# Optimization experiments

Hardware: AMD Instinct MI355X
Metric: run time of the kernel (lower is better)

Reference implementation:

```python
"""Hybrid decoder block: parallel mLSTM and GLA token mixers merged by learned per-channel sigmoid gates, followed by a SwiGLU channel mixer.

Inputs:  x (BATCH, SEQ, D_MODEL) float32 plus per-layer parameters (leading DEPTH axis).
Output:  (BATCH, SEQ, D_MODEL) float32.
16 learned meta tokens are prepended (left-aligned into their own leading chunk, preceded by inert
zero padding) and dropped at the end. All mixing is causal.
"""
import jax, jax.numpy as jnp
from jax import lax
import numpy as np

D_MODEL = 1024
BATCH = 1
SEQ = 16384
DEPTH = 1

N_META = 16
CHUNK = 64
EPS = 1e-6
M_HEADS = 4
M_DV = D_MODEL // M_HEADS
M_DQK = M_DV // 2
M_QK = M_HEADS * M_DQK
M_V = M_HEADS * M_DV
CONV_W = 4
F_BIAS = 3.0
G_HEADS = 4
G_DV = D_MODEL // G_HEADS
G_DK = G_DV // 2
G_QK = G_HEADS * G_DK
G_V = G_HEADS * G_DV
G_RANK = 16
G_TAU = 16.0
D_FF = ((8 * D_MODEL + 3 * 256 - 1) // (3 * 256)) * 256
PROJ_WIDTHS = (M_QK, M_QK, M_V, M_HEADS, M_HEADS, M_V, G_QK, G_QK, G_V, G_RANK, G_V, D_MODEL, D_MODEL)
N_PROJ = sum(PROJ_WIDTHS)


def rmsnorm(x, g):
    xf = x.astype(jnp.float32)
    y = xf * lax.rsqrt(jnp.mean(xf * xf, axis=-1, keepdims=True) + EPS)
    return (y * g.astype(jnp.float32)).astype(x.dtype)


def head_rmsnorm(h, g):
    y = h * lax.rsqrt(jnp.mean(h * h, axis=-1, keepdims=True) + EPS)
    return y * g.astype(jnp.float32)


def split_cols(p):
    idx = np.cumsum(np.array(PROJ_WIDTHS))[:-1]
    return jnp.split(p, idx, axis=-1)


def to_chunks(t, n_heads):
    b, tp = t.shape[:2]
    t = t.reshape(b, tp // CHUNK, CHUNK, n_heads, -1)
    return jnp.transpose(t, (0, 3, 1, 2, 4)).astype(jnp.float32)


def from_chunks(t):
    b, h, nc, l, d = t.shape
    return jnp.transpose(t, (0, 2, 3, 1, 4)).reshape(b, nc * l, h, d)


def causal_depthwise_conv(x, w, bias):
    k = w.shape[0]
    y = lax.conv_general_dilated(x, w[:, None, :].astype(x.dtype), window_strides=(1,),
                                 padding=[(k - 1, 0)], dimension_numbers=('NWC', 'WIO', 'NWC'),
                                 feature_group_count=x.shape[-1])
    return y + bias.astype(x.dtype)


def mlstm_chunkwise(q, k, v, logi, logf):
    '''Stabilised mLSTM matrix memory, chunkwise-parallel.
    q,k (B,H,NC,L,dqk); v (B,H,NC,L,dv); logi, logf (B,H,NC,L) float32.
    True state C_t = f_t C_{t-1} + i_t v_t k_t^T, n_t = f_t n_{t-1} + i_t k_t, carried as
    (C~, n~, m) with C = exp(m) C~.  h_t = C~ q / max(|n~ . q|, exp(-m_t)).
    '''
    L = q.shape[3]
    b = jnp.cumsum(logf, axis=-1)
    g = b[..., -1]
    causal = jnp.tril(jnp.ones((L, L), dtype=bool))
    dmat = jnp.where(causal, b[..., :, None] - b[..., None, :] + logi[..., None, :], -jnp.inf)
    wlog = g[..., None] - b + logi

    def step(carry, inp):
        C, n, m = carry
        kc, vc, wc, gc = inp
        m_new = jnp.maximum(gc + m, jnp.max(wc, axis=-1))
        a = jnp.exp(gc + m - m_new)
        w = jnp.exp(wc - m_new[..., None])
        C_new = a[..., None, None] * C + jnp.einsum('bhl,bhlv,bhlk->bhvk', w, vc, kc)
        n_new = a[..., None] * n + jnp.einsum('bhl,bhlk->bhk', w, kc)
        return (C_new, n_new, m_new), (C, n, m)

    bsz, nh, _, _, dqk = q.shape
    dv = v.shape[-1]
    init = (jnp.zeros((bsz, nh, dv, dqk), jnp.float32), jnp.zeros((bsz, nh, dqk), jnp.float32),
            jnp.zeros((bsz, nh), jnp.float32))
    xs = (jnp.moveaxis(k, 2, 0), jnp.moveaxis(v, 2, 0), jnp.moveaxis(wlog, 2, 0), jnp.moveaxis(g, 2, 0))
    _, (Cs, ns, ms) = lax.scan(step, init, xs)
    Cs = jnp.moveaxis(Cs, 0, 2)
    ns = jnp.moveaxis(ns, 0, 2)
    ms = jnp.moveaxis(ms, 0, 2)

    inter_log = b + ms[..., None]
    m_row = jnp.maximum(inter_log, jnp.max(dmat, axis=-1))
    sim = jnp.einsum('bhcjd,bhcsd->bhcjs', q, k)
    wts = jnp.exp(dmat - m_row[..., None]) * sim
    a_inter = jnp.exp(inter_log - m_row)
    num = (a_inter[..., None] * jnp.einsum('bhcvd,bhcjd->bhcjv', Cs, q)
           + jnp.einsum('bhcjs,bhcsv->bhcjv', wts, v))
    den = a_inter * jnp.einsum('bhcd,bhcjd->bhcj', ns, q) + jnp.sum(wts, axis=-1)
    return num / jnp.maximum(jnp.abs(den), jnp.exp(-m_row))[..., None]


def gla_chunked(q, k, v, loga):
    '''Gated linear attention: S_t = diag(alpha_t) S_{t-1} + k_t v_t^T, o_t = S_t^T q_t.
    q,k,loga (B,H,NC,L,dk); v (B,H,NC,L,dv); loga = log alpha <= 0, float32.
    '''
    L = q.shape[3]
    bc = jnp.cumsum(loga, axis=3)
    btot = bc[..., -1, :]
    q_dec = q * jnp.exp(bc)
    k_inv = k * jnp.exp(-bc)
    k_end = k * jnp.exp(btot[..., None, :] - bc)
    causal = jnp.tril(jnp.ones((L, L), dtype=bool))
    att = jnp.where(causal, jnp.einsum('bhcjd,bhcsd->bhcjs', q_dec, k_inv), 0.0)
    intra = jnp.einsum('bhcjs,bhcsv->bhcjv', att, v)

    def step(S, inp):
        ke, vc, bt = inp
        S_new = jnp.exp(bt)[..., None] * S + jnp.einsum('bhlk,bhlv->bhkv', ke, vc)
        return S_new, S

    bsz, nh, _, _, dk = q.shape
    dv = v.shape[-1]
    S0 = jnp.zeros((bsz, nh, dk, dv), jnp.float32)
    _, S_prev = lax.scan(step, S0, (jnp.moveaxis(k_end, 2, 0), jnp.moveaxis(v, 2, 0), jnp.moveaxis(btot, 2, 0)))
    S_prev = jnp.moveaxis(S_prev, 0, 2)
    return intra + jnp.einsum('bhcjk,bhckv->bhcjv', q_dec, S_prev)


def setup_inputs(seed: int = 0) -> dict:
    key = jax.random.key(seed)
    ks = jax.random.split(key, 24)
    f32 = jnp.float32
    nrm = lambda k, shape, s: jax.random.normal(k, shape, f32) * s
    m_gate_b = jnp.stack([nrm(ks[6], (DEPTH, M_HEADS), 0.01),
                          F_BIAS + nrm(ks[7], (DEPTH, M_HEADS), 0.1)], axis=1)
    return {
        'x': nrm(ks[0], (BATCH, SEQ, D_MODEL), 1.0),
        'meta_tokens': nrm(ks[1], (N_META, D_MODEL), 1.0),
        'norm1_g': 1.0 + nrm(ks[2], (DEPTH, D_MODEL), 0.02),
        'w_in': nrm(ks[3], (DEPTH, D_MODEL, N_PROJ), D_MODEL ** -0.5),
        'conv_w': nrm(ks[4], (DEPTH, CONV_W, 2 * M_QK), CONV_W ** -0.5),
        'conv_b': nrm(ks[5], (DEPTH, 2 * M_QK), 0.01),
        'm_gate_b': m_gate_b,
        'g_a2': nrm(ks[8], (DEPTH, G_RANK, G_QK), G_RANK ** -0.5),
        'g_a2_b': nrm(ks[9], (DEPTH, G_QK), 0.01),
        'm_head_g': 1.0 + nrm(ks[10], (DEPTH, M_HEADS, M_DV), 0.02),
        'g_head_g': 1.0 + nrm(ks[11], (DEPTH, G_HEADS, G_DV), 0.02),
        'w_branch_m': nrm(ks[12], (DEPTH, M_V, D_MODEL), M_V ** -0.5),
        'w_branch_g': nrm(ks[13], (DEPTH, G_V, D_MODEL), G_V ** -0.5),
        'w_out': nrm(ks[14], (DEPTH, D_MODEL, D_MODEL), D_MODEL ** -0.5),
        'norm2_g': 1.0 + nrm(ks[15], (DEPTH, D_MODEL), 0.02),
        'w_ff_gate': nrm(ks[16], (DEPTH, D_MODEL, D_FF), D_MODEL ** -0.5),
        'w_ff_up': nrm(ks[17], (DEPTH, D_MODEL, D_FF), D_MODEL ** -0.5),
        'w_ff_down': nrm(ks[18], (DEPTH, D_FF, D_MODEL), D_FF ** -0.5),
        'final_g': 1.0 + nrm(ks[19], (D_MODEL,), 0.02),
    }


def reference(x, meta_tokens, norm1_g, w_in, conv_w, conv_b, m_gate_b, g_a2, g_a2_b, m_head_g, g_head_g,
              w_branch_m, w_branch_g, w_out, norm2_g, w_ff_gate, w_ff_up, w_ff_down, final_g):
    f32 = jnp.float32
    bsz, _, d = x.shape
    dt = x.dtype
    n_pad = CHUNK - N_META
    meta = jnp.broadcast_to(meta_tokens.astype(dt)[None], (bsz, N_META, d))
    h = jnp.concatenate([jnp.zeros((bsz, n_pad, d), dt), meta, x], axis=1)
    tp = h.shape[1]
    valid = (jnp.arange(tp) >= n_pad)[None, :, None]

    for l in range(DEPTH):
        xn = rmsnorm(h, norm1_g[l])
        proj = jnp.where(valid, xn @ w_in[l].astype(dt), 0.0).astype(dt)
        (mq, mk, mv, mi, mf, mo, gq, gk, gv, ga, gr, gate_m, gate_g) = split_cols(proj)

        mqk = jax.nn.silu(causal_depthwise_conv(jnp.concatenate([mq, mk], axis=-1), conv_w[l], conv_b[l]))
        mq, mk = jnp.split(mqk, 2, axis=-1)
        logi = jnp.where(valid, mi.astype(f32) + m_gate_b[l, 0], -jnp.inf)
        logf = jnp.where(valid, jax.nn.log_sigmoid(mf.astype(f32) + m_gate_b[l, 1]), 0.0)
        hm = mlstm_chunkwise(to_chunks(mq, M_HEADS) * (M_DQK ** -0.5), to_chunks(mk, M_HEADS),
                             to_chunks(mv, M_HEADS), to_chunks(logi, M_HEADS)[..., 0],
                             to_chunks(logf, M_HEADS)[..., 0])
        hm = head_rmsnorm(from_chunks(hm), m_head_g[l]) * jax.nn.sigmoid(mo.astype(f32)).reshape(bsz, tp, M_HEADS, M_DV)
        y_m = hm.reshape(bsz, tp, M_V).astype(dt)

        za = ga @ g_a2[l].astype(dt) + g_a2_b[l].astype(dt)
        loga = jnp.where(valid, jax.nn.log_sigmoid(za.astype(f32)) / G_TAU, 0.0)
        hg = gla_chunked(to_chunks(gq, G_HEADS) * (G_DK ** -0.5), to_chunks(gk, G_HEADS),
                         to_chunks(gv, G_HEADS), to_chunks(loga, G_HEADS))
        hg = head_rmsnorm(from_chunks(hg), g_head_g[l]) * jax.nn.silu(gr.astype(f32)).reshape(bsz, tp, G_HEADS, G_DV)
        y_g = hg.reshape(bsz, tp, G_V).astype(dt)

        merged = (jax.nn.sigmoid(gate_m) * (y_m @ w_branch_m[l].astype(dt))
                  + jax.nn.sigmoid(gate_g) * (y_g @ w_branch_g[l].astype(dt)))
        h = h + merged @ w_out[l].astype(dt)

        hn = rmsnorm(h, norm2_g[l])
        ff = jax.nn.silu(hn @ w_ff_gate[l].astype(dt)) * (hn @ w_ff_up[l].astype(dt))
        h = h + ff @ w_ff_down[l].astype(dt)

    out = rmsnorm(h, final_g)
    return out[:, CHUNK:, :]
```

## Files before the change

### kernel.hip

```cpp
#include <hip/hip_runtime.h>
#include <hip/hip_cooperative_groups.h>
#include <cstdio>
#include <cstdint>
namespace cg = cooperative_groups;

#define LAS __attribute__((address_space(3)))
typedef unsigned short bf16_t;
typedef short bf16x8 __attribute__((ext_vector_type(8)));
typedef float f32x4 __attribute__((ext_vector_type(4)));
typedef unsigned u32x4 __attribute__((ext_vector_type(4)));
typedef unsigned u32x2 __attribute__((ext_vector_type(2)));

#ifndef N_LAUNCH_MODE
#define N_LAUNCH_MODE 1
#endif

constexpr int DM = 1024, SEQ = 16384, TP = SEQ + 64, NCH = 257, NPROJ = 8216, DFF = 2816;
constexpr float EPS = 1e-6f;
constexpr float QSCALE = 0.08838834764831845f;
constexpr int NSEG_M = 9, NSEG_G = 7;
__host__ __device__ constexpr int seg_start_b(bool ml, int g) { return ml ? (g * 257 + 4) / 9 : (g * 257 + 3) / 7; }

constexpr size_t MiB = 1u << 20;
constexpr size_t WS_SS1 = 0, WS_SS2 = 65536, WS_BAR = 131072, WS_PCNT = 147456, CTL_ZERO_BYTES = 163840;
// ... 131 lines not shown
        const char* nA = has_next ? (const char*)g.A + (size_t)nxt.pm * tstepA + (size_t)nxt.ks * g.ksA : cA; const char* nB = has_next ? (const char*)g.Bt + (size_t)nxt.pn * tstepB + (size_t)nxt.ks * g.ksB : cB;
        for (int t = 0; t < nt; t += 2) {
            const bool last = (t == nt - 2);
            const char* a1 = cA + (size_t)(t + 1) * kstep;
            const char* a2 = last ? nA : cA + (size_t)(t + 2) * kstep; const char* b2 = last ? nB : cB + (size_t)(t + 2) * kstep;
            const char* a3 = a2 + kstep; const char* b3 = b2 + kstep;
            PG8_LDB(B0, 0, 0); PG8_LDB(B1, 0, 1); PG8_SCHED; PG8_LDA(At, 0, 0); PG8_STAGE(PG8_SA(1, 1), a1 + hstepA, voffA);
            PG8_WAIT_V(8); PG8_WAIT_L(0); PG8_BAR; PG8_MMA(0, 0, At, B0); PG8_MMA(0, 1, At, B1); PG8_BAR; PG8_SCHED;
            PG8_LDA(At, 0, 1); PG8_STAGE(PG8_SB(0, 0), b2, voffB); PG8_STAGE(PG8_SB(0, 1), b2 + hstepB, voffB); PG8_STAGE(PG8_SA(0, 0), a2, voffA);
            PG8_WAIT_V(8); PG8_WAIT_L(0); PG8_BAR; PG8_MMA(1, 0, At, B0); PG8_MMA(1, 1, At, B1); PG8_BAR; PG8_SCHED;
            PG8_LDB(B0, 1, 0); PG8_LDB(B1, 1, 1); PG8_SCHED; PG8_LDA(At, 1, 0); PG8_STAGE(PG8_SA(0, 1), a2 + hstepA, voffA);
            PG8_WAIT_V(8); PG8_WAIT_L(0); PG8_BAR; PG8_MMA(0, 0, At, B0); PG8_MMA(0, 1, At, B1); PG8_BAR; PG8_SCHED;
            PG8_LDA(At, 1, 1); PG8_STAGE(PG8_SB(1, 0), b3, voffB); PG8_STAGE(PG8_SB(1, 1), b3 + hstepB, voffB); PG8_STAGE(PG8_SA(1, 0), a3, voffA);
            PG8_WAIT_V(8); PG8_WAIT_L(0); PG8_BAR; PG8_MMA(1, 0, At, B0); PG8_MMA(1, 1, At, B1); PG8_BAR; PG8_SCHED;
        }
        if (wr == 0) PG8_BAR;
        E(acc, cur, wr, wc, fr, fq);
        if (!has_next) break;
#pragma unroll
        for (int a = 0; a < 2; ++a)
#pragma unroll
            for (int b = 0; b < 2; ++b)
#pragma unroll
                for (int m = 0; m < 4; ++m)
#pragma unroll
                    for (int n = 0; n < 2; ++n) acc[a][b][m][n] = (f32x4){0.f, 0.f, 0.f, 0.f};
        cur = nxt; cA = nA; cB = nB; ++ui;
        if (wr == 1) PG8_BAR;
    }
    PG8_WAIT_V(0);
    PG8_BAR;
#undef PG8_SA
#undef PG8_SB
#undef PG8_STAGE
#undef PG8_LDA
#undef PG8_LDB
#undef PG8_MMA
#undef PG8_WAIT_V
#undef PG8_WAIT_L
#undef PG8_BAR
#undef PG8_SCHED
}

__device__ __forceinline__ u32x4 pack8(const f32x4 v0, const f32x4 v1) { u32x4 w; w.x = cvt_pk_bf16(v0[0], v0[1]); w.y = cvt_pk_bf16(v0[2], v0[3]); w.z = cvt_pk_bf16(v1[0], v1[1]); w.w = cvt_pk_bf16(v1[2], v1[3]); return w; }
__device__ __forceinline__ void unpack8(const u32x4 w, f32x4& v0, f32x4& v1) { v0 = (f32x4){bf_lo(w.x), bf_hi(w.x), bf_lo(w.y), bf_hi(w.y)}; v1 = (f32x4){bf_lo(w.z), bf_hi(w.z), bf_lo(w.w), bf_hi(w.w)}; }

struct EpiQKV {
    bf16_t* rawqk; bf16_t* vbuf;
    __device__ __forceinline__ void operator()(const f32x4 (&acc)[2][2][4][2], const Unit& u, int wr, int wc, int fr, int fq) const {
        int colt = u.pn * BM; bf16_t* base = rawqk; if (colt >= 2048) { base = vbuf; colt -= 2048; }
        const int row0 = 64 + u.pm * BM + wr * 64 + fr, col0 = colt + wc * 32 + 8 * fq;
#pragma unroll
        for (int ai = 0; ai < 2; ++ai)
#pragma unroll
            for (int m = 0; m < 4; ++m) { bf16_t* rowp = base + (size_t)(row0 + ai * HALF + m * 16) * 2048 + col0;
#pragma unroll
                for (int bj = 0; bj < 2; ++bj) *(u32x4*)(rowp + bj * HALF) = pack8(acc[ai][bj][m][0], acc[ai][bj][m][1]); }
    }
};

struct EpiGate {
    bf16_t* H; bf16_t* G2; const float* hss; const float* mg; const float* gg;
    __device__ __forceinline__ void operator()(const f32x4 (&acc)[2][2][4][2], const Unit& u, int wr, int wc, int fr, int fq) const {
        const int row0 = u.pm * BM + wr * 64 + fr;
        if (u.pn >= 8) {
            const int col0 = (u.pn - 8) * BM + wc * 32 + 8 * fq;
#pragma unroll
            for (int ai = 0; ai < 2; ++ai)
#pragma unroll
                for (int m = 0; m < 4; ++m) { bf16_t* rowp = G2 + (size_t)(row0 + ai * HALF + m * 16) * 2048 + col0;
#pragma unroll
                    for (int bj = 0; bj < 2; ++bj) { f32x4 v0 = acc[ai][bj][m][0], v1 = acc[ai][bj][m][1];
#pragma unroll
                        for (int e = 0; e < 4; ++e) { v0[e] = sigmoidf_(v0[e]); v1[e] = sigmoidf_(v1[e]); }
                        *(u32x4*)(rowp + bj * HALF) = pack8(v0, v1); } }
        } else {
            const int br = u.pn >> 2, head = u.pn & 3;
            const float* gain = (br ? gg : mg) + head * 256 + wc * 32 + 8 * fq;
            f32x4 gv[2][2];
#pragma unroll
            for (int bj = 0; bj < 2; ++bj) { gv[bj][0] = *(const f32x4*)(gain + bj * HALF); gv[bj][1] = *(const f32x4*)(gain + bj * HALF + 4); }
            const int col0 = br * 1024 + head * 256 + wc * 32 + 8 * fq;
#pragma unroll
            for (int ai = 0; ai < 2; ++ai)
#pragma unroll
                for (int m = 0; m < 4; ++m) { const int row = row0 + ai * HALF + m * 16;
                    const f32x4 s0 = *(const f32x4*)(hss + (size_t)row * 64 + br * 32 + head * 8), s1 = *(const f32x4*)(hss + (size_t)row * 64 + br * 32 + head * 8 + 4);
                    const float ssum = ((s0[0] + s0[1]) + (s0[2] + s0[3])) + ((s1[0] + s1[1]) + (s1[2] + s1[3]));
                    const float rstd = __builtin_amdgcn_rsqf(ssum * (1.f / 256.f) + EPS);
                    bf16_t* rowp = H + (size_t)row * 2048 + col0;
#pragma unroll
                    for (int bj = 0; bj < 2; ++bj) { f32x4 a0 = acc[ai][bj][m][0], a1 = acc[ai][bj][m][1], h0, h1;
                        unpack8(*(const u32x4*)(rowp + bj * HALF), h0, h1);
#pragma unroll
                        for (int e = 0; e < 4; ++e) { const float g0 = br ? siluf_(a0[e]) : sigmoidf_(a0[e]), g1 = br ? siluf_(a1[e]) : sigmoidf_(a1[e]);
                            h0[e] = h0[e] * rstd * gv[bj][0][e] * g0; h1[e] = h1[e] * rstd * gv[bj][1][e] * g1; }
                        *(u32x4*)(rowp + bj * HALF) = pack8(h0, h1); } }
        }
    }
};

struct EpiMerge {
    bf16_t* MG; const bf16_t* G2;
    __device__ __forceinline__ void operator()(const f32x4 (&acc)[2][2][4][2], const Unit& u, int wr, int wc, int fr, int fq) const {
        const int row0 = u.pm * BM + wr * 64 + fr, col0 = u.pn * BM + wc * 32 + 8 * fq;
#pragma unroll
        for (int ai = 0; ai < 2; ++ai)
#pragma unroll
            for (int m = 0; m < 4; ++m) { const int row = row0 + ai * HALF + m * 16;
                bf16_t* rowp = MG + (size_t)row * 1024 + col0; const bf16_t* gp = G2 + (size_t)row * 2048 + u.ks * 1024 + col0;
#pragma unroll
                for (int bj = 0; bj < 2; ++bj) { f32x4 g0, g1; unpack8(*(const u32x4*)(gp + bj * HALF), g0, g1);
                    f32x4 v0 = acc[ai][bj][m][0] * g0, v1 = acc[ai][bj][m][1] * g1;
                    if (u.ks) { f32x4 p0, p1; unpack8(*(const u32x4*)(rowp + bj * HALF), p0, p1); v0 = v0 + p0; v1 = v1 + p1; }
                    *(u32x4*)(rowp + bj * HALF) = pack8(v0, v1); } }
    }
};

struct EpiResid {
    const float* resid; bf16_t* h1b; float* sumsq;
    __device__ __forceinline__ void operator()(const f32x4 (&acc)[2][2][4][2], const Unit& u, int wr, int wc, int fr, int fq) const {
        const int row0 = u.pm * BM + wr * 64 + fr, col0 = u.pn * BM + wc * 32 + 8 * fq;
#pragma unroll
        for (int ai = 0; ai < 2; ++ai)
#pragma unroll
            for (int m = 0; m < 4; ++m) { const int row = row0 + ai * HALF + m * 16; float ss = 0.f;
#pragma unroll
                for (int bj = 0; bj < 2; ++bj) { const size_t o = (size_t)row * 1024 + col0 + bj * HALF;
                    const f32x4 v0 = *(const f32x4*)(resid + o) + acc[ai][bj][m][0], v1 = *(const f32x4*)(resid + o + 4) + acc[ai][bj][m][1];
                    ss += (v0[0] * v0[0] + v0[1] * v0[1]) + (v0[2] * v0[2] + v0[3] * v0[3]) + (v1[0] * v1[0] + v1[1] * v1[1]) + (v1[2] * v1[2] + v1[3] * v1[3]);
                    *(u32x4*)(h1b + o) = pack8(v0, v1); }
                ss += __shfl_xor(ss, 16); ss += __shfl_xor(ss, 32);
                if (fq == 0) __hip_atomic_fetch_add(sumsq + row, ss, __ATOMIC_RELAXED, __HIP_MEMORY_SCOPE_AGENT); }
    }
};

struct EpiFF {
    bf16_t* FF; const float* sumsq;
    __device__ __forceinline__ void operator()(const f32x4 (&acc)[2][2][4][2], const Unit& u, int wr, int wc, int fr, int fq) const {
        const int row0 = u.pm * BM + wr * 64 + fr, col0 = u.pn * HALF + wc * 32 + 8 * fq;
#pragma unroll
        for (int ai = 0; ai < 2; ++ai)
#pragma unroll
            for (int m = 0; m < 4; ++m) { const int row = row0 + ai * HALF + m * 16;
                const float r = __builtin_amdgcn_rsqf(sumsq[row] * (1.f / 1024.f) + EPS);
                f32x4 v0, v1;
#pragma unroll
                for (int e = 0; e < 4; ++e) { v0[e] = siluf_(r * acc[ai][0][m][0][e]) * (r * acc[ai][1][m][0][e]); v1[e] = siluf_(r * acc[ai][0][m][1][e]) * (r * acc[ai][1][m][1][e]); }
                *(u32x4*)(FF + (size_t)row * DFF + col0) = pack8(v0, v1); }
    }
};

struct EpiFinal {
    float* out; const bf16_t* h1b; const float* fg; float* sumsq; unsigned* cnt;
    __device__ __forceinline__ void operator()(f32x4 (&acc)[2][2][4][2], const Unit& u, int wr, int wc, int fr, int fq) const {
        const int row0 = u.pm * BM + wr * 64 + fr, col0 = u.pn * BM + wc * 32 + 8 * fq;
#pragma unroll
        for (int ai = 0; ai < 2; ++ai)
#pragma unroll
            for (int m = 0; m < 4; ++m) { const int row = row0 + ai * HALF + m * 16; float ss = 0.f;
#pragma unroll
                for (int bj = 0; bj < 2; ++bj) { const size_t o = (size_t)row * 1024 + col0 + bj * HALF;
                    f32x4 r0, r1; unpack8(*(const u32x4*)(h1b + o), r0, r1);
                    const f32x4 v0 = r0 + acc[ai][bj][m][0], v1 = r1 + acc[ai][bj][m][1];
                    acc[ai][bj][m][0] = v0; acc[ai][bj][m][1] = v1;
                    ss += (v0[0] * v0[0] + v0[1] * v0[1]) + (v0[2] * v0[2] + v0[3] * v0[3]) + (v1[0] * v1[0] + v1[1] * v1[1]) + (v1[2] * v1[2] + v1[3] * v1[3]); }
                ss += __shfl_xor(ss, 16); ss += __shfl_xor(ss, 32);
                if (fq == 0) __hip_atomic_fetch_add(sumsq + row, ss, __ATOMIC_RELAXED, __HIP_MEMORY_SCOPE_AGENT); }
        asm volatile("s_waitcnt vmcnt(0)" ::: "memory");
        __syncthreads();
        if (threadIdx.x == 0) {
            __threadfence();
            unsigned* c = cnt + u.pm * 64;
            __hip_atomic_fetch_add(c, 1u, __ATOMIC_RELAXED, __HIP_MEMORY_SCOPE_AGENT);
            unsigned sp = 0;
            while (__hip_atomic_load(c, __ATOMIC_RELAXED, __HIP_MEMORY_SCOPE_AGENT) < 4u) { __builtin_amdgcn_s_sleep(1); if (++sp > (1u << 22)) break; }
            __threadfence();
        }
        __syncthreads();
        f32x4 gv[2][2];
#pragma unroll
        for (int bj = 0; bj < 2; ++bj) { gv[bj][0] = *(const f32x4*)(fg + col0 + bj * HALF); gv[bj][1] = *(const f32x4*)(fg + col0 + bj * HALF + 4); }
#pragma unroll
        for (int ai = 0; ai < 2; ++ai)
#pragma unroll
            for (int m = 0; m < 4; ++m) { const int row = row0 + ai * HALF + m * 16;
                const float ssum = __hip_atomic_load(sumsq + row, __ATOMIC_RELAXED, __HIP_MEMORY_SCOPE_AGENT);
                const float rs = __builtin_amdgcn_rsqf(ssum * (1.f / 1024.f) + EPS);
#pragma unroll
                for (int bj = 0; bj < 2; ++bj) { const size_t o = (size_t)row * 1024 + col0 + bj * HALF;
                    *(f32x4*)(out + o) = acc[ai][bj][m][0] * rs * gv[bj][0]; *(f32x4*)(out + o + 4) = acc[ai][bj][m][1] * rs * gv[bj][1]; } }
    }
};
}


#define XB_TMO      128
#define XB_XCNT(j)  (256  + 64 * (j))
#define XB_XSUB(j)  (1280 + 64 * (j))
#define XB_XGEN(j)  (2304 + 64 * (j))
#define XB_TOP      3328
#define XB_TOPGEN   3392
#define XCD_BAR_WORDS 3456
#define XB_SPIN_CAP (1u << 18)
__device__ __forceinline__ unsigned xb_ld(unsigned* p)              { return __hip_atomic_load(p, __ATOMIC_RELAXED, __HIP_MEMORY_SCOPE_AGENT); }
__device__ __forceinline__ unsigned xb_add(unsigned* p, unsigned v) { return __hip_atomic_fetch_add(p, v, __ATOMIC_RELAXED, __HIP_MEMORY_SCOPE_AGENT); }
__device__ __forceinline__ unsigned xb_xcc_id() { return (unsigned)__builtin_amdgcn_s_getreg((3 << 11) | 20) & 0xFu; }
#define XB_SPIN(cond, bar) do { unsigned _sp = 0; while (cond) { __builtin_amdgcn_s_sleep(1); \
    if ((++_sp & 255u) == 0u) { if (xb_ld(&(bar)[XB_TMO])) break; if (_sp > XB_SPIN_CAP) { atomicAdd(&(bar)[XB_TMO], 1u); break; } } } } while (0)
struct XcdBarrier { unsigned* bar; unsigned x; volatile LAS unsigned* st; };
__device__ __forceinline__ XcdBarrier xcd_barrier_post(unsigned* bar, volatile LAS unsigned* st) {
    XcdBarrier b; b.bar = bar; b.x = xb_xcc_id(); b.st = st;
    if (threadIdx.x == 0) (void)xb_add(&bar[XB_XCNT(b.x)], 1u);
    return b;
}
__device__ __forceinline__ void xcd_barrier_complete(unsigned* bar, unsigned x, unsigned& nloc, unsigned& nx) {
    const unsigned G = gridDim.x * gridDim.y * gridDim.z;
    unsigned sum, cnt, mine, sp = 0u;
    for (;;) {
        sum = 0u; cnt = 0u; mine = 0u;
#pragma unroll
        for (unsigned j = 0; j < 16; ++j) { const unsigned c = xb_ld(&bar[XB_XCNT(j)]); sum += c; cnt += (c > 0u) ? 1u : 0u; mine = (j == x) ? c : mine; }
        if (sum == G) break;
        __builtin_amdgcn_s_sleep(1);
        if ((++sp & 255u) == 0u) { if (xb_ld(&bar[XB_TMO])) break; if (sp > XB_SPIN_CAP) { atomicAdd(&bar[XB_TMO], 1u); break; } }
    }
    nloc = mine > 0u ? mine : 1u; nx = cnt > 0u ? cnt : 1u;
}
__device__ __forceinline__ void xcd_barrier(const XcdBarrier& b) {
    asm volatile("s_waitcnt vmcnt(0)" ::: "memory");
    __syncthreads();
    if (threadIdx.x == 0) {
        unsigned* bar = b.bar;
        __builtin_amdgcn_s_waitcnt(0);
        unsigned nloc = b.st[0], nx = b.st[1];
        if (nloc == 0u) { xcd_barrier_complete(bar, b.x, nloc, nx); b.st[0] = nloc; b.st[1] = nx; }
        const unsigned old = xb_add(&bar[XB_XSUB(b.x)], 1u);
        const unsigned gen = old / nloc;
        if (old + 1u == (gen + 1u) * nloc) {
            __builtin_amdgcn_fence(__ATOMIC_RELEASE, "agent");
            asm volatile("s_waitcnt vmcnt(0)" ::: "memory");
            const unsigned og = xb_add(&bar[XB_TOP], 1u);
            const unsigned tg = og / nx;
            if (og + 1u == (tg + 1u) * nx) xb_add(&bar[XB_TOPGEN], 1u);
            else XB_SPIN(xb_ld(&bar[XB_TOPGEN]) == tg, bar);
            __builtin_amdgcn_fence(__ATOMIC_ACQUIRE, "agent");
            xb_add(&bar[XB_XGEN(b.x)], 1u);
            asm volatile("s_waitcnt vmcnt(0)" ::: "memory");
        } else {
            XB_SPIN(xb_ld(&bar[XB_XGEN(b.x)]) == gen, bar);
            __builtin_amdgcn_fence(__ATOMIC_ACQUIRE, "agent");
            asm volatile("s_waitcnt vmcnt(0)" ::: "memory");
        }
    }
    __syncthreads();
}

struct Params { const float* in[19]; float* out; unsigned char* ws; int ph_lo, ph_hi; };

__device__ __forceinline__ void transpose_item(const float* W, int ldw, int K, bf16_t* WT, int kb, int nb, LAS float* scr, int lane, const float* ksc) {
    const int k0 = 64 * kb, n0 = 32 * nb;
    const float* Wl = W + (size_t)(k0 + (lane >> 5)) * ldw + n0 + (lane & 31);
#pragma unroll
    for (int hh = 0; hh < 2; ++hh) { float tv[16];
#pragma unroll
        for (int i = 0; i < 16; ++i) tv[i] = Wl[(size_t)(2 * (16 * hh + i)) * ldw];
        if (ksc) {
#pragma unroll
            for (int i = 0; i < 16; ++i) tv[i] *= ksc[k0 + 2 * (16 * hh + i) + (lane >> 5)]; }
#pragma unroll
        for (int i = 0; i < 16; ++i) { const int kk = 2 * (16 * hh + i) + (lane >> 5); scr[kk * 33 + (lane & 31)] = tv[i]; } }
    asm volatile("s_waitcnt lgkmcnt(0)" ::: "memory");
    const int c = lane & 7;
#pragma unroll
    for (int j = 0; j < 4; ++j) { const int n = (lane >> 3) + 8 * j; const LAS float* s = scr + (8 * c) * 33 + n;
        u32x4 o; o.x = cvt_pk_bf16(s[0 * 33], s[1 * 33]); o.y = cvt_pk_bf16(s[2 * 33], s[3 * 33]); o.z = cvt_pk_bf16(s[4 * 33], s[5 * 33]); o.w = cvt_pk_bf16(s[6 * 33], s[7 * 33]);
        *(u32x4*)(WT + (size_t)(n0 + n) * K + k0 + 8 * c) = o; }
    asm volatile("s_waitcnt lgkmcnt(0)" ::: "memory");
}

constexpr int TR_NITEMS = 3072 + 1024 + 1536 + 2816 + 1408;
__device__ __forceinline__ void transpose_global_item(const Params& p, int it, LAS float* scr, int lane) {
    unsigned char* ws = p.ws; const float* w_in = p.in[3];
    int r = it; const float* src; int ldw, K = 1024, kb, nb; bf16_t* dst; const float* ksc = nullptr;
    if (r < 3072) { const int pc = r >> 9; r &= 511; kb = r >> 5; nb = r & 31; ldw = NPROJ;
        const int so = pc == 0 ? 0 : pc == 1 ? 3080 : pc == 2 ? 1024 : pc == 3 ? 4104 : pc == 4 ? 2056 : 5144;
        src = w_in + so; dst = (bf16_t*)(ws + (pc < 4 ? WS_WTA : WS_WTB)) + (size_t)(pc < 4 ? pc : pc - 4) * 1048576; }
    else if ((r -= 3072) < 1024) { kb = r >> 6; nb = r & 63; ldw = NPROJ; src = w_in + 6168; dst = (bf16_t*)(ws + WS_WTB) + (size_t)2 * 1048576; }
    else if ((r -= 1024) < 1536) { const int pc = r >> 9; r &= 511; kb = r >> 5; nb = r & 31; ldw = 1024; src = p.in[11 + pc]; dst = (bf16_t*)(ws + WS_WTBM) + (size_t)pc * 1048576; }
    else if ((r -= 1536) < 2816) { const int q = r >> 6; r &= 63; kb = r >> 2; nb = r & 3; const int i = q >> 1, isup = q & 1; ldw = DFF;
        src = p.in[15 + isup] + 128 * i; dst = (bf16_t*)(ws + WS_WTFF) + (size_t)(256 * i + 128 * isup) * 1024; ksc = p.in[14]; }
    else { r -= 2816; kb = r >> 5; nb = r & 31; ldw = 1024; K = DFF; src = p.in[17]; dst = (bf16_t*)(ws + WS_WTD); }
    transpose_item(src, ldw, K, dst, kb, nb, scr, lane, ksc);
}
constexpr int TR_DEF1_LO = 2048, TR_DEF1_HI = 3072;
constexpr int TR_DEF2_LO = 8448;

__device__ __forceinline__ void p0_prologue(const Params& p, LAS unsigned char* L) {
    const int tid = threadIdx.x, lane = tid & 63, wave = __builtin_amdgcn_readfirstlane(tid >> 6);
    const int G = gridDim.x, gw = blockIdx.x * 8 + wave, NGW = G * 8;
    unsigned char* ws = p.ws;
    const float* w_in = p.in[3];
    {
        LAS float* scr = (LAS float*)(L + wave * 8448);
        if (G == 256) { constexpr int NV = TR_NITEMS - (TR_DEF1_HI - TR_DEF1_LO) - (TR_NITEMS - TR_DEF2_LO);
            for (int v = gw; v < NV; v += NGW) transpose_global_item(p, v < TR_DEF1_LO ? v : v + (TR_DEF1_HI - TR_DEF1_LO), scr, lane); }
        else { for (int it = gw; it < TR_NITEMS; it += NGW) transpose_global_item(p, it, scr, lane); }
    }
    __syncthreads();
    {
        LAS float* xT = (LAS float*)L;
        LAS float* red = (LAS float*)(L + 65536);
#pragma unroll
        for (int rr = 0; rr < 2; ++rr) { const int row = 2 * wave + rr; const f32x4* xr = (const f32x4*)(p.in[1] + (size_t)row * 1024) + lane; const f32x4* gr = (const f32x4*)p.in[2] + lane;
            f32x4 v[4]; float s = 0.f;
#pragma unroll
            for (int j = 0; j < 4; ++j) { v[j] = xr[64 * j]; s += (v[j][0] * v[j][0] + v[j][1] * v[j][1]) + (v[j][2] * v[j][2] + v[j][3] * v[j][3]); }
            const float rstd = __builtin_amdgcn_rsqf(wave_sum(s) * (1.f / 1024.f) + EPS);
#pragma unroll
            for (int j = 0; j < 4; ++j) { const f32x4 gq = gr[64 * j];
#pragma unroll
                for (int e = 0; e < 4; ++e) xT[(256 * j + 4 * lane + e) * 16 + row] = v[j][e] * rstd * gq[e]; } }
        __syncthreads();
        for (int cg0 = blockIdx.x * 16; cg0 < 4096; cg0 += G * 16) {
            const int ci = lane & 15, kq = lane >> 4, dcol = cg0 + ci;
            const int scol = dcol < 1024 ? dcol : dcol < 2048 ? 3080 + (dcol - 1024) : dcol < 3072 ? 1024 + (dcol - 2048) : 4104 + (dcol - 3072);
            float a[16];
#pragma unroll
            for (int r = 0; r < 16; ++r) a[r] = 0.f;
            const int kbase = 128 * wave + kq;
            const float* wp = w_in + (size_t)kbase * NPROJ + scol;
#pragma unroll
            for (int ib = 0; ib < 2; ++ib) { float wv[16];
#pragma unroll
                for (int i = 0; i < 16; ++i) wv[i] = wp[(size_t)(4 * (16 * ib + i)) * NPROJ];
#pragma unroll
                for (int i = 0; i < 16; ++i) { const LAS f32x4* xp = (const LAS f32x4*)(xT + (kbase + 4 * (16 * ib + i)) * 16);
#pragma unroll
                    for (int q = 0; q < 4; ++q) { const f32x4 xv = xp[q];
#pragma unroll
                        for (int e = 0; e < 4; ++e) a[4 * q + e] += xv[e] * wv[i]; }
                    __builtin_amdgcn_sched_barrier(0); } }
#pragma unroll
            for (int r = 0; r < 16; ++r) { a[r] += __shfl_xor(a[r], 16); a[r] += __shfl_xor(a[r], 32); }
            if (kq == 0) {
#pragma unroll
                for (int r = 0; r < 16; ++r) red[(wave * 16 + r) * 16 + ci] = a[r]; }
            __syncthreads();
            if (tid < 256) { const int row = tid >> 4, cc = tid & 15, dc = cg0 + cc; float sm = 0.f;
#pragma unroll
                for (int w = 0; w < 8; ++w) sm += red[(w * 16 + row) * 16 + cc];
                bf16_t* dst = dc < 2048 ? (bf16_t*)(ws + WS_R1) + (size_t)(48 + row) * 2048 + dc : (bf16_t*)(ws + WS_R2) + (size_t)(48 + row) * 2048 + (dc - 2048);
                *dst = f2bf(sm); }
            __syncthreads();
        }
    }
    {
        LAS float* Wsm = (LAS float*)L;
#pragma unroll
        for (int b0 = 0; b0 < 48; b0 += 16) { float tv[16];
#pragma unroll
            for (int i = 0; i < 16; ++i) { const int idx = tid + 512 * (b0 + i); const int k = idx / 24, c = idx - k * 24; const int sc = c < 8 ? 2048 + c : 5128 + (c - 8); tv[i] = w_in[(size_t)k * NPROJ + sc]; }
#pragma unroll
            for (int i = 0; i < 16; ++i) { const int idx = tid + 512 * (b0 + i); const int k = idx / 24, c = idx - k * 24; Wsm[c * 1028 + k] = tv[i]; } }
        __syncthreads();
        float* GI = (float*)(ws + WS_GI); float* GF = (float*)(ws + WS_GF); float* GA = (float*)(ws + WS_GA);
        bf16_t* XN = (bf16_t*)((unsigned char*)p.out + OUT_XN);
        const float bsel = lane < 8 ? p.in[6][lane] : 0.f;
        const f32x4* gr = (const f32x4*)p.in[2] + lane;
        f32x4 g1v[4];
#pragma unroll
        for (int j = 0; j < 4; ++j) g1v[j] = gr[64 * j];
        f32x4 vn[4];
        { const int r = gw; const f32x4* xr = (const f32x4*)(r >= SEQ ? p.in[1] + (size_t)(r - SEQ) * 1024 : p.in[0] + (size_t)r * 1024) + lane;
#pragma unroll
            for (int j = 0; j < 4; ++j) vn[j] = (r < SEQ + 16) ? xr[64 * j] : (f32x4){0.f, 0.f, 0.f, 0.f}; }
        for (int r = gw; r < SEQ + 16; r += NGW) {
            const bool ismeta = r >= SEQ; const int t = ismeta ? 48 + (r - SEQ) : 64 + r;
            f32x4 v[4]; float s = 0.f;
#pragma unroll
            for (int j = 0; j < 4; ++j) { v[j] = vn[j]; s += (v[j][0] * v[j][0] + v[j][1] * v[j][1]) + (v[j][2] * v[j][2] + v[j][3] * v[j][3]); }
            { const int r2 = r + NGW; if (r2 < SEQ + 16) { const f32x4* xr = (const f32x4*)(r2 >= SEQ ? p.in[1] + (size_t)(r2 - SEQ) * 1024 : p.in[0] + (size_t)r2 * 1024) + lane;
#pragma unroll
                for (int j = 0; j < 4; ++j) vn[j] = xr[64 * j]; } }
            const float rstd = __builtin_amdgcn_rsqf(wave_sum(s) * (1.f / 1024.f) + EPS);
#pragma unroll
            for (int j = 0; j < 4; ++j) v[j] = v[j] * rstd * g1v[j];
            if (!ismeta) { u32x2* o8 = (u32x2*)(XN + (size_t)r * 1024) + lane;
#pragma unroll
                for (int j = 0; j < 4; ++j) { u32x2 o; o.x = cvt_pk_bf16(v[j][0], v[j][1]); o.y = cvt_pk_bf16(v[j][2], v[j][3]); o8[64 * j] = o; } }
// ... 228 lines not shown
            mrun = mn; }
        else { const f32x4 b4 = *(const LAS f32x4*)(sRow + dt * 16 + fq * 4); dec = (f32x4){__expf(b4[0]), __expf(b4[1]), __expf(b4[2]), __expf(b4[3])}; btacc += b4; }
        if (PASSC && c > 0) {
            f32x4 ai[NT], ae[NT];
#pragma unroll
            for (int q = 0; q < NT; ++q) { ai[q] = (f32x4){0.f, 0.f, 0.f, 0.f}; ae[q] = (f32x4){0.f, 0.f, 0.f, 0.f}; }
#pragma unroll
            for (int ks = 0; ks < 2; ++ks) { const bf16x8 wf = *(const LAS bf16x8*)(sW + (jt * 16 + fr) * 72 + ks * 32 + fq * 8);
#pragma unroll
                for (int q = 0; q < NT; ++q) { const int vt = q < 2 ? 2 * vh + q : 4; const bf16x8 vf = *(const LAS bf16x8*)(sVt + (vt * 16 + fr) * 72 + ks * 32 + fq * 8); ai[q] = MFMA16(vf, wf, ai[q]); } }
#pragma unroll
            for (int ks = 0; ks < 4; ++ks) { const bf16x8 af = *(const LAS bf16x8*)(sAq + (jt * 16 + fr) * 136 + ks * 32 + fq * 8);
#pragma unroll
                for (int q = 0; q < NT; ++q) { const int vt = q < 2 ? 2 * vh + q : 4; const bf16x8 cf = *(const LAS bf16x8*)(sCb + (vt * 16 + fr) * 136 + ks * 32 + fq * 8); ae[q] = MFMA16(cf, af, ae[q]); } }
            float dn = 1.f;
            if (ML) { const float denv = a_int * ae[NT - 1][0] + r_int * ai[NT - 1][0]; const float den = __shfl(denv, fr); dn = __builtin_amdgcn_rcpf(fmaxf(fabsf(den), clampv)); }
            const int row = (c - 1) * 64 + jt * 16 + fr; float ss = 0.f;
#pragma unroll
            for (int q = 0; q < 2; ++q) { f32x4 hv;
#pragma unroll
                for (int i = 0; i < 4; ++i) { hv[i] = ML ? (a_int * ae[q][i] + r_int * ai[q][i]) * dn : (ae[q][i] + ai[q][i]); ss += hv[i] * hv[i]; }
                u32x2 w; w.x = cvt_pk_bf16(hv[0], hv[1]); w.y = cvt_pk_bf16(hv[2], hv[3]);
                *(u32x2*)(H + (size_t)row * 2048 + br * 1024 + h * 256 + sl * 64 + (2 * vh + q) * 16 + fq * 4) = w; }
            ss += __shfl_xor(ss, 16); ss += __shfl_xor(ss, 32);
            if (fq == 0) HSS[(size_t)row * 64 + br * 32 + h * 8 + sl * 2 + vh] = ss;
        }
        f32x4 dl[NVT];
#pragma unroll
        for (int vt = 0; vt < NVT; ++vt) dl[vt] = (f32x4){0.f, 0.f, 0.f, 0.f};
#pragma unroll
        for (int ks = 0; ks < 2; ++ks) { const bf16x8 kf = *(const LAS bf16x8*)(sKt + (dt * 16 + fr) * 72 + ks * 32 + fq * 8);
#pragma unroll
            for (int vt = 0; vt < NVT; ++vt) { const bf16x8 vf = *(const LAS bf16x8*)(sVt + (vt * 16 + fr) * 72 + ks * 32 + fq * 8); dl[vt] = MFMA16(kf, vf, dl[vt]); } }
        LDS_BARRIER();
#pragma unroll
        for (int vt = 0; vt < NVT; ++vt) { if (ML) st[vt] = st[vt] * a_c + dl[vt] * u_c; else st[vt] = st[vt] * dec + dl[vt];
            if (PASSC) { u32x2 w; w.x = cvt_pk_bf16(st[vt][0], st[vt][1]); w.y = cvt_pk_bf16(st[vt][2], st[vt][3]); *(LAS u32x2*)(sCb + (vt * 16 + fr) * 136 + dt * 16 + fq * 4) = w; } }
    }
#undef SCAN_LOAD
#undef SCAN_WRITE
    if (!PASSC) {
#pragma unroll
        for (int vt = 0; vt < NVT; ++vt) SEG[((size_t)(item * 8 + dt) * 5 + vt) * 64 + lane] = st[vt];
        if (!ML && sl == 0 && fr == 0) *(f32x4*)((float*)(ws + WS_SEGBT) + (size_t)(h * 8 + g) * 128 + dt * 16 + fq * 4) = btacc;
    }
    LDS_BARRIER();
}

__device__ __forceinline__ void scan_phase(const Params& p, LAS unsigned char* L, const bool passC) {
    for (int b = blockIdx.x; b < 256; b += gridDim.x) {
        const int x = b & 7, y = b >> 3, qid = x + 8 * (y >> 2), sl = y & 3;
        const bool ml = qid < 4 * NSEG_M;
        const int qq = ml ? qid : qid - 4 * NSEG_M, ns = ml ? NSEG_M : NSEG_G, h = qq / ns, g = qq - h * ns;
        if (!passC && g == ns - 1) continue;
        if (passC) { if (ml) scan_item<true, true>(p, L, qid, h, sl, g); else scan_item<false, true>(p, L, qid, h, sl, g); }
        else { if (ml) scan_item<true, false>(p, L, qid, h, sl, g); else scan_item<false, false>(p, L, qid, h, sl, g); }
    }
}

__global__ void __launch_bounds__(512, 2) fwd_megakernel(Params p) {
    extern __shared__ __attribute__((aligned(16))) unsigned char lds_raw[];
    LAS unsigned char* L = (LAS unsigned char*)lds_raw;
    cg::grid_group grid = cg::this_grid();
    const int lo = p.ph_lo, hi = p.ph_hi, G = gridDim.x;
    unsigned char* ws = p.ws;
#define IN(k) (lo <= (k) && (k) < hi)
#define SEAM(k) do { if (IN(k) && IN((k) + 1)) xcd_barrier(bar); } while (0)
    if (lo < 0) grid.sync();
    if (threadIdx.x < 16) ((LAS unsigned*)(L + MISC_OFF))[threadIdx.x] = 0u;
    __syncthreads();
    XcdBarrier bar = xcd_barrier_post((unsigned*)(ws + WS_BAR), (volatile LAS unsigned*)(L + MISC_OFF));
    if (IN(0)) p0_prologue(p, L);
    SEAM(0);
    if (IN(1)) { pg8::Gemm g{(const bf16_t*)((const unsigned char*)p.out + OUT_XN), (const bf16_t*)(ws + WS_WTA), SEQ, 4096, 1024, 1024, 0, 0};
        pg8::StaticOrder S; S.init(SEQ, 4096, G, (int)blockIdx.x);
        pg8::EpiQKV E{(bf16_t*)(ws + WS_R1), (bf16_t*)(ws + WS_R2)};
        pg8::gemm_phase<pg8::EpiQKV, pg8::StaticOrder>(L, g, S, E); }
    SEAM(1);
    if (IN(2)) x_phase<false>(p, L, (int)blockIdx.x, (G == 256 ? (NCH - 1) * 8 : NCH * 8), G);
    SEAM(2);
    if (IN(3)) {
        if (G == 256) { const int b = blockIdx.x, x = b & 7, y = b >> 3, qid = x + 8 * (y >> 2), sl = y & 3; const bool ml = qid < 4 * NSEG_M;
            const int qq = ml ? qid : qid - 4 * NSEG_M, ns = ml ? NSEG_M : NSEG_G, hh = qq / ns, gg = qq - hh * ns;
            if (gg == ns - 1 && sl == 0) { const int it = (NCH - 1) * 8 + (ml ? 0 : 4) + hh; x_phase<true>(p, L, it, it + 1, 256); }
            if (gg == ns - 1 && sl != 0) {
                const int wv = __builtin_amdgcn_readfirstlane(threadIdx.x >> 6), wi = (((ml ? 0 : 4) + hh) * 3 + (sl - 1)) * 8 + wv;
                LAS float* scr = (LAS float*)(L + wv * 8448);
                for (int it = TR_DEF1_LO + wi; it < TR_DEF1_HI; it += 192) transpose_global_item(p, it, scr, (int)(threadIdx.x & 63)); } }
        scan_phase(p, L, false);
    }
    SEAM(3);
    if (IN(4)) scan_phase(p, L, true);
    SEAM(4);
    if (IN(5)) { pg8::Gemm g{(const bf16_t*)((const unsigned char*)p.out + OUT_XN), (const bf16_t*)(ws + WS_WTB), SEQ, 4096, 1024, 1024, 0, 0};
        pg8::StaticOrder S; S.init(SEQ, 4096, G, (int)blockIdx.x);
        pg8::EpiGate E{(bf16_t*)(ws + WS_R1), (bf16_t*)(ws + WS_R2), (const float*)(ws + WS_HSS), p.in[9], p.in[10]};
        pg8::gemm_phase<pg8::EpiGate, pg8::StaticOrder>(L, g, S, E); }
    SEAM(5);
    if (IN(6)) { pg8::Gemm g{(const bf16_t*)(ws + WS_R1), (const bf16_t*)(ws + WS_WTBM), SEQ, 1024, 1024, 2048, (size_t)1024 * 2, (size_t)2 * MiB};
        pg8::TwoPassOrder S; S.init(SEQ, 1024, G, (int)blockIdx.x);
        pg8::EpiMerge E{(bf16_t*)(ws + WS_AQ), (const bf16_t*)(ws + WS_R2)};
        pg8::gemm_phase<pg8::EpiMerge, pg8::TwoPassOrder>(L, g, S, E); }
    SEAM(6);
    if (IN(7)) { pg8::Gemm g{(const bf16_t*)(ws + WS_AQ), (const bf16_t*)(ws + WS_WTO), SEQ, 1024, 1024, 1024, 0, 0};
        pg8::StaticOrder S; S.init(SEQ, 1024, G, (int)blockIdx.x);
        pg8::EpiResid E{p.in[0], (bf16_t*)(ws + WS_KU), (float*)(ws + WS_SS1)};
        pg8::gemm_phase<pg8::EpiResid, pg8::StaticOrder>(L, g, S, E); }
    SEAM(7);
    if (IN(8)) { pg8::Gemm g{(const bf16_t*)(ws + WS_KU), (const bf16_t*)(ws + WS_WTFF), SEQ, 2 * DFF, 1024, 1024, 0, 0};
        pg8::StaticOrder S; S.init(SEQ, 2 * DFF, G, (int)blockIdx.x);
        pg8::EpiFF E{(bf16_t*)(ws + WS_FF), (const float*)(ws + WS_SS1)};
        pg8::gemm_phase<pg8::EpiFF, pg8::StaticOrder>(L, g, S, E);
        if (G == 256 && blockIdx.x >= 128) {
            const int wv = __builtin_amdgcn_readfirstlane(threadIdx.x >> 6), wi = ((int)blockIdx.x - 128) * 8 + wv;
            LAS float* scr = (LAS float*)(L + wv * 8448);
            for (int it = TR_DEF2_LO + wi; it < TR_NITEMS; it += 1024) transpose_global_item(p, it, scr, (int)(threadIdx.x & 63)); } }
    SEAM(8);
    if (IN(9)) { pg8::Gemm g{(const bf16_t*)(ws + WS_FF), (const bf16_t*)(ws + WS_WTD), SEQ, 1024, DFF, DFF, 0, 0};
        pg8::StaticOrder S; S.init(SEQ, 1024, G, (int)blockIdx.x);
        pg8::EpiFinal E{p.out, (const bf16_t*)(ws + WS_KU), p.in[18], (float*)(ws + WS_SS2), (unsigned*)(ws + WS_PCNT)};
        pg8::gemm_phase<pg8::EpiFinal, pg8::StaticOrder>(L, g, S, E); }
#undef IN
#undef SEAM
}

extern "C" void kernel_launch(void* const* d_in, const int* in_sizes, int n_in, void* d_out, int out_size, void* d_ws, size_t ws_size, hipStream_t stream) {
    static int grid = 0;
    if (grid == 0) {
        if (n_in != 19 || out_size != SEQ * DM || ws_size < WS_END) { fprintf(stderr, "kernel_launch: unexpected sizes (n_in %d out %d ws %zu)\n", n_in, out_size, ws_size); grid = -1; return; }
        int dev = 0, cus = 0, per_cu = 0;
        (void)hipGetDevice(&dev); (void)hipDeviceGetAttribute(&cus, hipDeviceAttributeMultiprocessorCount, dev);
        if (hipFuncSetAttribute((const void*)fwd_megakernel, hipFuncAttributeMaxDynamicSharedMemorySize, LDS_BYTES) != hipSuccess) { fprintf(stderr, "kernel_launch: hipFuncSetAttribute failed\n"); grid = -1; return; }
        if (hipOccupancyMaxActiveBlocksPerMultiprocessor(&per_cu, (const void*)fwd_megakernel, 512, LDS_BYTES) != hipSuccess || per_cu < 1) { fprintf(stderr, "kernel_launch: occupancy query says %d\n", per_cu); per_cu = 1; }
        (void)hipGetLastError();
        grid = cus * 1;
        if (grid <= 0) grid = 256;
    }
    if (grid < 0) return;
    if (hipMemsetAsync(d_ws, 0, CTL_ZERO_BYTES, stream) != hipSuccess) { fprintf(stderr, "kernel_launch: memset failed\n"); return; }
    Params a{};
    for (int i = 0; i < 19; ++i) a.in[i] = (const float*)d_in[i];
    a.out = (float*)d_out; a.ws = (unsigned char*)d_ws;
#if N_LAUNCH_MODE == 1
    a.ph_lo = 0; a.ph_hi = 10;
    void* args[] = {&a};
    hipError_t e = hipLaunchCooperativeKernel((const void*)fwd_megakernel, dim3(grid), dim3(512), args, LDS_BYTES, stream);
    if (e != hipSuccess) fprintf(stderr, "cooperative launch failed: %s (grid %d)\n", hipGetErrorString(e), grid);
#else
    for (int ph = 0; ph < 10; ++ph) { a.ph_lo = ph; a.ph_hi = ph + 1;
        hipLaunchKernelGGL(fwd_megakernel, dim3(grid), dim3(512), LDS_BYTES, stream, a); }
#endif
}
```

Measured before the change: 922.6 us.

## Batch epilogue global loads and undo deferred weight-transpose scheduling

The gate, merge and FF GEMM epilogues now issue all their global loads (head sum-of-squares, H tiles, gate values, partial sums, row norms) up front before computing, so memory latency overlaps instead of serializing per row. Separately, the weight transposes that had been pushed into idle blocks during the scan and FF phases are moved back into the prologue. All weights are now transposed before phase 1 on every grid size. This simplifies the schedule but lengthens the prologue and raises register pressure in the epilogues.

Measured after the change: 918.4 us. Within noise of the previous version (-0.5%).

```diff
diff --git a/kernel.hip b/kernel.hip
--- a/kernel.hip
+++ b/kernel.hip
@@ -237,20 +237,32 @@
             for (int bj = 0; bj < 2; ++bj) { gv[bj][0] = *(const f32x4*)(gain + bj * HALF); gv[bj][1] = *(const f32x4*)(gain + bj * HALF + 4); }
             const int col0 = br * 1024 + head * 256 + wc * 32 + 8 * fq;
 #pragma unroll
-            for (int ai = 0; ai < 2; ++ai)
+            for (int ai = 0; ai < 2; ++ai) {
+                float rs4[4];
+                {   f32x4 sa[4], sb[4];
+#pragma unroll
+                    for (int m = 0; m < 4; ++m) { const int row = row0 + ai * HALF + m * 16;
+                        sa[m] = *(const f32x4*)(hss + (size_t)row * 64 + br * 32 + head * 8); sb[m] = *(const f32x4*)(hss + (size_t)row * 64 + br * 32 + head * 8 + 4); }
+#pragma unroll
+                    for (int m = 0; m < 4; ++m) { const f32x4 s0 = sa[m], s1 = sb[m];
+                        const float ssum = ((s0[0] + s0[1]) + (s0[2] + s0[3])) + ((s1[0] + s1[1]) + (s1[2] + s1[3]));
+                        rs4[m] = __builtin_amdgcn_rsqf(ssum * (1.f / 256.f) + EPS); } }
+                u32x4 hraw[4][2];
+#pragma unroll
+                for (int m = 0; m < 4; ++m)
+#pragma unroll
+                    for (int bj = 0; bj < 2; ++bj) hraw[m][bj] = *(const u32x4*)(H + (size_t)(row0 + ai * HALF + m * 16) * 2048 + col0 + bj * HALF);
 #pragma unroll
                 for (int m = 0; m < 4; ++m) { const int row = row0 + ai * HALF + m * 16;
-                    const f32x4 s0 = *(const f32x4*)(hss + (size_t)row * 64 + br * 32 + head * 8), s1 = *(const f32x4*)(hss + (size_t)row * 64 + br * 32 + head * 8 + 4);
-                    const float ssum = ((s0[0] + s0[1]) + (s0[2] + s0[3])) + ((s1[0] + s1[1]) + (s1[2] + s1[3]));
-                    const float rstd = __builtin_amdgcn_rsqf(ssum * (1.f / 256.f) + EPS);
+                    const float rstd = rs4[m];
                     bf16_t* rowp = H + (size_t)row * 2048 + col0;
 #pragma unroll
                     for (int bj = 0; bj < 2; ++bj) { f32x4 a0 = acc[ai][bj][m][0], a1 = acc[ai][bj][m][1], h0, h1;
-                        unpack8(*(const u32x4*)(rowp + bj * HALF), h0, h1);
+                        unpack8(hraw[m][bj], h0, h1);
 #pragma unroll
                         for (int e = 0; e < 4; ++e) { const float g0 = br ? siluf_(a0[e]) : sigmoidf_(a0[e]), g1 = br ? siluf_(a1[e]) : sigmoidf_(a1[e]);
                             h0[e] = h0[e] * rstd * gv[bj][0][e] * g0; h1[e] = h1[e] * rstd * gv[bj][1][e] * g1; }
-                        *(u32x4*)(rowp + bj * HALF) = pack8(h0, h1); } }
+                        *(u32x4*)(rowp + bj * HALF) = pack8(h0, h1); } } }
         }
     }
 };
@@ -260,15 +272,19 @@
     __device__ __forceinline__ void operator()(const f32x4 (&acc)[2][2][4][2], const Unit& u, int wr, int wc, int fr, int fq) const {
         const int row0 = u.pm * BM + wr * 64 + fr, col0 = u.pn * BM + wc * 32 + 8 * fq;
 #pragma unroll
-        for (int ai = 0; ai < 2; ++ai)
-#pragma unroll
-            for (int m = 0; m < 4; ++m) { const int row = row0 + ai * HALF + m * 16;
-                bf16_t* rowp = MG + (size_t)row * 1024 + col0; const bf16_t* gp = G2 + (size_t)row * 2048 + u.ks * 1024 + col0;
-#pragma unroll
-                for (int bj = 0; bj < 2; ++bj) { f32x4 g0, g1; unpack8(*(const u32x4*)(gp + bj * HALF), g0, g1);
-                    f32x4 v0 = acc[ai][bj][m][0] * g0, v1 = acc[ai][bj][m][1] * g1;
-                    if (u.ks) { f32x4 p0, p1; unpack8(*(const u32x4*)(rowp + bj * HALF), p0, p1); v0 = v0 + p0; v1 = v1 + p1; }
-                    *(u32x4*)(rowp + bj * HALF) = pack8(v0, v1); } }
+        for (int ai = 0; ai < 2; ++ai) {
+            u32x4 gr[4][2], pr[4][2];
+#pragma unroll
+            for (int m = 0; m < 4; ++m)
+#pragma unroll
+                for (int bj = 0; bj < 2; ++bj) { const int row = row0 + ai * HALF + m * 16;
+                    gr[m][bj] = *(const u32x4*)(G2 + (size_t)row * 2048 + u.ks * 1024 + col0 + bj * HALF);
+                    pr[m][bj] = u.ks ? *(const u32x4*)(MG + (size_t)row * 1024 + col0 + bj * HALF) : (u32x4){0u, 0u, 0u, 0u}; }
+#pragma unroll
+            for (int m = 0; m < 4; ++m) { const int row = row0 + ai * HALF + m * 16; bf16_t* rowp = MG + (size_t)row * 1024 + col0;
+#pragma unroll
+                for (int bj = 0; bj < 2; ++bj) { f32x4 g0, g1, p0, p1; unpack8(gr[m][bj], g0, g1); unpack8(pr[m][bj], p0, p1);
+                    *(u32x4*)(rowp + bj * HALF) = pack8(acc[ai][bj][m][0] * g0 + p0, acc[ai][bj][m][1] * g1 + p1); } } }
     }
 };
 
@@ -294,11 +310,16 @@
     bf16_t* FF; const float* sumsq;
     __device__ __forceinline__ void operator()(const f32x4 (&acc)[2][2][4][2], const Unit& u, int wr, int wc, int fr, int fq) const {
         const int row0 = u.pm * BM + wr * 64 + fr, col0 = u.pn * HALF + wc * 32 + 8 * fq;
+        float ssq[2][4];
 #pragma unroll
         for (int ai = 0; ai < 2; ++ai)
 #pragma unroll
+            for (int m = 0; m < 4; ++m) ssq[ai][m] = sumsq[row0 + ai * HALF + m * 16];
+#pragma unroll
+        for (int ai = 0; ai < 2; ++ai)
+#pragma unroll
             for (int m = 0; m < 4; ++m) { const int row = row0 + ai * HALF + m * 16;
-                const float r = __builtin_amdgcn_rsqf(sumsq[row] * (1.f / 1024.f) + EPS);
+                const float r = __builtin_amdgcn_rsqf(ssq[ai][m] * (1.f / 1024.f) + EPS);
                 f32x4 v0, v1;
 #pragma unroll
                 for (int e = 0; e < 4; ++e) { v0[e] = siluf_(r * acc[ai][0][m][0][e]) * (r * acc[ai][1][m][0][e]); v1[e] = siluf_(r * acc[ai][0][m][1][e]) * (r * acc[ai][1][m][1][e]); }
@@ -434,23 +455,6 @@
     asm volatile("s_waitcnt lgkmcnt(0)" ::: "memory");
 }
 
-constexpr int TR_NITEMS = 3072 + 1024 + 1536 + 2816 + 1408;
-__device__ __forceinline__ void transpose_global_item(const Params& p, int it, LAS float* scr, int lane) {
-    unsigned char* ws = p.ws; const float* w_in = p.in[3];
-    int r = it; const float* src; int ldw, K = 1024, kb, nb; bf16_t* dst; const float* ksc = nullptr;
-    if (r < 3072) { const int pc = r >> 9; r &= 511; kb = r >> 5; nb = r & 31; ldw = NPROJ;
-        const int so = pc == 0 ? 0 : pc == 1 ? 3080 : pc == 2 ? 1024 : pc == 3 ? 4104 : pc == 4 ? 2056 : 5144;
-        src = w_in + so; dst = (bf16_t*)(ws + (pc < 4 ? WS_WTA : WS_WTB)) + (size_t)(pc < 4 ? pc : pc - 4) * 1048576; }
-    else if ((r -= 3072) < 1024) { kb = r >> 6; nb = r & 63; ldw = NPROJ; src = w_in + 6168; dst = (bf16_t*)(ws + WS_WTB) + (size_t)2 * 1048576; }
-    else if ((r -= 1024) < 1536) { const int pc = r >> 9; r &= 511; kb = r >> 5; nb = r & 31; ldw = 1024; src = p.in[11 + pc]; dst = (bf16_t*)(ws + WS_WTBM) + (size_t)pc * 1048576; }
-    else if ((r -= 1536) < 2816) { const int q = r >> 6; r &= 63; kb = r >> 2; nb = r & 3; const int i = q >> 1, isup = q & 1; ldw = DFF;
-        src = p.in[15 + isup] + 128 * i; dst = (bf16_t*)(ws + WS_WTFF) + (size_t)(256 * i + 128 * isup) * 1024; ksc = p.in[14]; }
-    else { r -= 2816; kb = r >> 5; nb = r & 31; ldw = 1024; K = DFF; src = p.in[17]; dst = (bf16_t*)(ws + WS_WTD); }
-    transpose_item(src, ldw, K, dst, kb, nb, scr, lane, ksc);
-}
-constexpr int TR_DEF1_LO = 2048, TR_DEF1_HI = 3072;
-constexpr int TR_DEF2_LO = 8448;
-
 __device__ __forceinline__ void p0_prologue(const Params& p, LAS unsigned char* L) {
     const int tid = threadIdx.x, lane = tid & 63, wave = __builtin_amdgcn_readfirstlane(tid >> 6);
     const int G = gridDim.x, gw = blockIdx.x * 8 + wave, NGW = G * 8;
@@ -458,9 +462,19 @@
     const float* w_in = p.in[3];
     {
         LAS float* scr = (LAS float*)(L + wave * 8448);
-        if (G == 256) { constexpr int NV = TR_NITEMS - (TR_DEF1_HI - TR_DEF1_LO) - (TR_NITEMS - TR_DEF2_LO);
-            for (int v = gw; v < NV; v += NGW) transpose_global_item(p, v < TR_DEF1_LO ? v : v + (TR_DEF1_HI - TR_DEF1_LO), scr, lane); }
-        else { for (int it = gw; it < TR_NITEMS; it += NGW) transpose_global_item(p, it, scr, lane); }
+        constexpr int NITEMS = 3072 + 1024 + 1536 + 2816 + 1408;
+        for (int it = gw; it < NITEMS; it += NGW) {
+            int r = it; const float* src; int ldw, K = 1024, kb, nb; bf16_t* dst; const float* ksc = nullptr;
+            if (r < 3072) { const int pc = r >> 9; r &= 511; kb = r >> 5; nb = r & 31; ldw = NPROJ;
+                const int so = pc == 0 ? 0 : pc == 1 ? 3080 : pc == 2 ? 1024 : pc == 3 ? 4104 : pc == 4 ? 2056 : 5144;
+                src = w_in + so; dst = (bf16_t*)(ws + (pc < 4 ? WS_WTA : WS_WTB)) + (size_t)(pc < 4 ? pc : pc - 4) * 1048576; }
+            else if ((r -= 3072) < 1024) { kb = r >> 6; nb = r & 63; ldw = NPROJ; src = w_in + 6168; dst = (bf16_t*)(ws + WS_WTB) + (size_t)2 * 1048576; }
+            else if ((r -= 1024) < 1536) { const int pc = r >> 9; r &= 511; kb = r >> 5; nb = r & 31; ldw = 1024; src = p.in[11 + pc]; dst = (bf16_t*)(ws + WS_WTBM) + (size_t)pc * 1048576; }
+            else if ((r -= 1536) < 2816) { const int q = r >> 6; r &= 63; kb = r >> 2; nb = r & 3; const int i = q >> 1, isup = q & 1; ldw = DFF;
+                src = p.in[15 + isup] + 128 * i; dst = (bf16_t*)(ws + WS_WTFF) + (size_t)(256 * i + 128 * isup) * 1024; ksc = p.in[14]; }
+            else { r -= 2816; kb = r >> 5; nb = r & 31; ldw = 1024; K = DFF; src = p.in[17]; dst = (bf16_t*)(ws + WS_WTD); }
+            transpose_item(src, ldw, K, dst, kb, nb, scr, lane, ksc);
+        }
     }
     __syncthreads();
     {
@@ -855,11 +869,7 @@
     if (IN(3)) {
         if (G == 256) { const int b = blockIdx.x, x = b & 7, y = b >> 3, qid = x + 8 * (y >> 2), sl = y & 3; const bool ml = qid < 4 * NSEG_M;
             const int qq = ml ? qid : qid - 4 * NSEG_M, ns = ml ? NSEG_M : NSEG_G, hh = qq / ns, gg = qq - hh * ns;
-            if (gg == ns - 1 && sl == 0) { const int it = (NCH - 1) * 8 + (ml ? 0 : 4) + hh; x_phase<true>(p, L, it, it + 1, 256); }
-            if (gg == ns - 1 && sl != 0) {
-                const int wv = __builtin_amdgcn_readfirstlane(threadIdx.x >> 6), wi = (((ml ? 0 : 4) + hh) * 3 + (sl - 1)) * 8 + wv;
-                LAS float* scr = (LAS float*)(L + wv * 8448);
-                for (int it = TR_DEF1_LO + wi; it < TR_DEF1_HI; it += 192) transpose_global_item(p, it, scr, (int)(threadIdx.x & 63)); } }
+            if (gg == ns - 1 && sl == 0) { const int it = (NCH - 1) * 8 + (ml ? 0 : 4) + hh; x_phase<true>(p, L, it, it + 1, 256); } }
         scan_phase(p, L, false);
     }
     SEAM(3);
@@ -883,11 +893,7 @@
     if (IN(8)) { pg8::Gemm g{(const bf16_t*)(ws + WS_KU), (const bf16_t*)(ws + WS_WTFF), SEQ, 2 * DFF, 1024, 1024, 0, 0};
         pg8::StaticOrder S; S.init(SEQ, 2 * DFF, G, (int)blockIdx.x);
         pg8::EpiFF E{(bf16_t*)(ws + WS_FF), (const float*)(ws + WS_SS1)};
-        pg8::gemm_phase<pg8::EpiFF, pg8::StaticOrder>(L, g, S, E);
-        if (G == 256 && blockIdx.x >= 128) {
-            const int wv = __builtin_amdgcn_readfirstlane(threadIdx.x >> 6), wi = ((int)blockIdx.x - 128) * 8 + wv;
-            LAS float* scr = (LAS float*)(L + wv * 8448);
-            for (int it = TR_DEF2_LO + wi; it < TR_NITEMS; it += 1024) transpose_global_item(p, it, scr, (int)(threadIdx.x & 63)); } }
+        pg8::gemm_phase<pg8::EpiFF, pg8::StaticOrder>(L, g, S, E); }
     SEAM(8);
     if (IN(9)) { pg8::Gemm g{(const bf16_t*)(ws + WS_FF), (const bf16_t*)(ws + WS_WTD), SEQ, 1024, DFF, DFF, 0, 0};
         pg8::StaticOrder S; S.init(SEQ, 1024, G, (int)blockIdx.x);
```
